# Optimization experiments

Measured on AMD Instinct MI355X. Metric: run time of the kernel, lower is better.

Reference implementation:

```python
import math
import jax
import jax.numpy as jnp
from jax import lax

D_MODEL = 1024
BATCH = 8
SEQ = 8192
DEPTH = 2
DEC_BATCH = 16
DEC_SEQ = 16
PAST_LEN = 1024

CHUNK = 64
N_EVEN = (DEPTH + 1) // 2
N_ODD = DEPTH // 2
RMS_EPS = 1e-6
L2_EPS = 1e-6

S5_WIDTH = D_MODEL // 2
S5_GROUP = 16
S5_GROUPS = S5_WIDTH // S5_GROUP
S5_P = 64

GDN_DK = 128
GDN_DV = 128
GDN_HEADS = (D_MODEL - S5_WIDTH) // GDN_DV
GDN_QK = GDN_HEADS * GDN_DK
GDN_V = GDN_HEADS * GDN_DV
GDN_CONV = 4
GDN_CONV_CH = 2 * GDN_QK + GDN_V

OFF_QKV = S5_WIDTH
OFF_Z = OFF_QKV + GDN_CONV_CH
OFF_B = OFF_Z + GDN_V
OFF_A = OFF_B + GDN_HEADS
IN_COLS = OFF_A + GDN_HEADS
D_MIX_AB = S5_WIDTH + GDN_V

SWA_HEADS = 16
SWA_KV_HEADS = 4
SWA_GROUPS = SWA_HEADS // SWA_KV_HEADS
SWA_HEAD_DIM = 64
WINDOW = 128
WIN_CHUNKS = -(-WINDOW // CHUNK)
KV_WIN = min(WINDOW, PAST_LEN)

D_FF = -(-8 * D_MODEL // (3 * 256)) * 256


def rmsnorm(x, w):
    xf = x.astype(jnp.float32)
    y = xf * lax.rsqrt(jnp.mean(xf * xf, axis=-1, keepdims=True) + RMS_EPS)
    return (y * w.astype(jnp.float32)).astype(x.dtype)


def l2norm(x):
    return x * lax.rsqrt(jnp.sum(x * x, axis=-1, keepdims=True) + L2_EPS)


def swiglu(h, w_gate, w_up, w_down):
    return (jax.nn.silu(h @ w_gate) * (h @ w_up)) @ w_down


def s5_mixer(u, x0_re, x0_im, lam_re, lam_im, log_dt, b_re, b_im, c_re, c_im, d, w_glu, b_glu, chunk):
    f32 = jnp.float32
    bsz, L, _ = u.shape
    n = L // chunk
    uf = u.astype(f32).reshape(bsz, L, S5_GROUPS, S5_GROUP)
    lam = lax.complex(lam_re.astype(f32), lam_im.astype(f32))
    dt = jnp.exp(log_dt.astype(f32))[:, None]
    lam_bar = jnp.exp(lam * dt)
    b_bar = ((lam_bar - 1.0) / lam)[..., None] * lax.complex(b_re.astype(f32), b_im.astype(f32))
    c = lax.complex(c_re.astype(f32), c_im.astype(f32))
    a_blk = jnp.broadcast_to(lam_bar, (bsz, chunk, S5_GROUPS, S5_P))

    def combine(e1, e2):
        a1, b1 = e1
        a2, b2 = e2
        return a1 * a2, a2 * b1 + b2

    def step(carry, u_blk):
        bu = jnp.einsum('gpc,btgc->btgp', b_bar, u_blk.astype(jnp.complex64))
        bu = bu.at[:, 0].add(lam_bar * carry)
        _, xs = lax.associative_scan(combine, (a_blk, bu), axis=1)
        y_blk = jnp.einsum('gcp,btgp->btgc', c, xs).real
        return xs[:, -1], y_blk

    x0 = lax.complex(x0_re.astype(f32), x0_im.astype(f32))
    u_blocks = jnp.moveaxis(uf.reshape(bsz, n, chunk, S5_GROUPS, S5_GROUP), 1, 0)
    x_last, y = lax.scan(step, x0, u_blocks)
    y = jnp.moveaxis(y, 0, 1).reshape(bsz, L, S5_GROUPS, S5_GROUP)
    y = y + d.astype(f32).reshape(S5_GROUPS, S5_GROUP) * uf
    y = y.reshape(bsz, L, S5_WIDTH).astype(u.dtype)
    z = jax.nn.gelu(y)
    out = z * jax.nn.sigmoid(z @ w_glu + b_glu)
    return out, x_last.real, x_last.imag


def causal_conv(x, buf, w):
    L = x.shape[1]
    xp = jnp.concatenate([buf.astype(x.dtype), x], axis=1)
    y = xp[:, 0:L] * w[0]
    for j in range(1, GDN_CONV):
        y = y + xp[:, j:j + L] * w[j]
    return y, xp[:, -(GDN_CONV - 1):]


def gated_delta_chunked(q, k, v, g, beta, s0, chunk):
    bsz, L, H, _ = q.shape
    n = L // chunk

    def blk(t):
        t = t.reshape((bsz, n, chunk, H) + t.shape[3:])
        return jnp.moveaxis(t, 3, 1)

    q, k, v, g, beta = blk(q), blk(k), blk(v), blk(g), blk(beta)
    gc = jnp.cumsum(g, axis=-1)
    idx = jnp.arange(chunk)
    incl = idx[:, None] >= idx[None, :]
    strict = idx[:, None] > idx[None, :]
    decay = jnp.exp(jnp.where(incl, gc[..., :, None] - gc[..., None, :], -jnp.inf))
    kb = k * beta[..., None]
    a_mat = jnp.where(strict, jnp.einsum('bhnid,bhnjd->bhnij', kb, k) * decay, 0.0)
    eye = jnp.eye(chunk, dtype=q.dtype)
    t_inv = lax.linalg.triangular_solve(a_mat + eye, jnp.broadcast_to(eye, a_mat.shape),
                                        left_side=True, lower=True, unit_diagonal=True)
    gexp = jnp.exp(gc)[..., None]
    u_val = t_inv @ (v * beta[..., None])
    w_key = t_inv @ (kb * gexp)
    q_dec = q * gexp
    attn = jnp.einsum('bhnid,bhnjd->bhnij', q, k) * decay
    k_dec = k * jnp.exp(gc[..., -1:] - gc)[..., None]
    g_last = jnp.exp(gc[..., -1])

    def step(s, xs):
        u_c, w_c, q_c, a_c, k_c, gl = xs
        v_new = u_c - w_c @ s
        o = q_c @ s + a_c @ v_new
        s = s * gl[..., None, None] + jnp.swapaxes(k_c, -1, -2) @ v_new
        return s, o

    xs = tuple(jnp.moveaxis(t, 2, 0) for t in (u_val, w_key, q_dec, attn, k_dec, g_last))
    s_fin, o = lax.scan(step, s0, xs)
    o = jnp.moveaxis(jnp.moveaxis(o, 0, 2), 1, 3).reshape(bsz, L, H, -1)
    return o, s_fin


def gdn_mixer(qkv, z, b, a, conv_buf, s0, conv_w, a_log, dt_bias, norm_w, chunk):
    f32 = jnp.float32
    bsz, L, _ = qkv.shape
    y, new_buf = causal_conv(qkv, conv_buf, conv_w)
    y = jax.nn.silu(y).astype(f32)
    q = l2norm(y[..., :GDN_QK].reshape(bsz, L, GDN_HEADS, GDN_DK)) * (GDN_DK ** -0.5)
    k = l2norm(y[..., GDN_QK:2 * GDN_QK].reshape(bsz, L, GDN_HEADS, GDN_DK))
    v = y[..., 2 * GDN_QK:].reshape(bsz, L, GDN_HEADS, GDN_DV)
    beta = jax.nn.sigmoid(b.astype(f32))
    g = -jnp.exp(a_log.astype(f32)) * jax.nn.softplus(a.astype(f32) + dt_bias.astype(f32))
    o, s_fin = gated_delta_chunked(q, k, v, g, beta, s0.astype(f32), chunk)
    o = rmsnorm(o, norm_w) * jax.nn.silu(z.astype(f32).reshape(bsz, L, GDN_HEADS, GDN_DV))
    return o.reshape(bsz, L, GDN_V).astype(qkv.dtype), s_fin, new_buf


def mixer_ab(h, x0_re, x0_im, s0, conv_buf, w_in, lam_re, lam_im, log_dt, b_re, b_im, c_re, c_im,
             d, w_glu, b_glu, conv_w, a_log, dt_bias, norm_w, w_out, chunk):
    proj = h @ w_in
    a_out, x_re, x_im = s5_mixer(proj[..., :OFF_QKV], x0_re, x0_im, lam_re, lam_im, log_dt,
                                 b_re, b_im, c_re, c_im, d, w_glu, b_glu, chunk)
    b_out, s_fin, new_buf = gdn_mixer(proj[..., OFF_QKV:OFF_Z], proj[..., OFF_Z:OFF_B],
                                      proj[..., OFF_B:OFF_A], proj[..., OFF_A:IN_COLS],
                                      conv_buf, s0, conv_w, a_log, dt_bias, norm_w, chunk)
    out = jnp.concatenate([a_out, b_out], axis=-1) @ w_out
    return out, x_re, x_im, s_fin, new_buf


def sink_softmax(scores, sinks):
    sk = jnp.broadcast_to(sinks.astype(jnp.float32).reshape(SWA_KV_HEADS, SWA_GROUPS, 1, 1),
                          scores.shape[:-1] + (1,))
    return jax.nn.softmax(jnp.concatenate([scores, sk], axis=-1), axis=-1)[..., :-1]


def swa_prompt(h, wq, wk, wv, sinks, wo):
    bsz, L, _ = h.shape
    n = L // CHUNK
    span = (WIN_CHUNKS + 1) * CHUNK
    q = (h @ wq).reshape(bsz, n, CHUNK, SWA_KV_HEADS, SWA_GROUPS, SWA_HEAD_DIM)
    k = (h @ wk).reshape(bsz, L, SWA_KV_HEADS, SWA_HEAD_DIM)
    v = (h @ wv).reshape(bsz, L, SWA_KV_HEADS, SWA_HEAD_DIM)
    pad = ((0, 0), (WIN_CHUNKS, 0), (0, 0), (0, 0), (0, 0))
    kp = jnp.pad(k.reshape(bsz, n, CHUNK, SWA_KV_HEADS, SWA_HEAD_DIM), pad)
    vp = jnp.pad(v.reshape(bsz, n, CHUNK, SWA_KV_HEADS, SWA_HEAD_DIM), pad)
    kband = jnp.concatenate([kp[:, j:j + n] for j in range(WIN_CHUNKS + 1)], axis=2)
    vband = jnp.concatenate([vp[:, j:j + n] for j in range(WIN_CHUNKS + 1)], axis=2)
    key_chunk = jnp.arange(n)[:, None] - WIN_CHUNKS + jnp.arange(span)[None, :] // CHUNK
    valid = key_chunk >= 0
    scores = jnp.einsum('bnqkgd,bnskd->bnkgqs', q, kband).astype(jnp.float32) * (SWA_HEAD_DIM ** -0.5)
    scores = jnp.where(valid[None, :, None, None, None, :], scores, -1e30)
    p = sink_softmax(scores, sinks).astype(vband.dtype)
    o = jnp.einsum('bnkgqs,bnskd->bnqkgd', p, vband).reshape(bsz, L, SWA_HEADS * SWA_HEAD_DIM)
    return o @ wo, k[:, -KV_WIN:], v[:, -KV_WIN:]


def swa_sample(h, cache_k, cache_v, wq, wk, wv, sinks, wo):
    bsz, L, _ = h.shape
    q = (h @ wq).reshape(bsz, L, SWA_KV_HEADS, SWA_GROUPS, SWA_HEAD_DIM)
    k_new = (h @ wk).reshape(bsz, L, SWA_KV_HEADS, SWA_HEAD_DIM)
    v_new = (h @ wv).reshape(bsz, L, SWA_KV_HEADS, SWA_HEAD_DIM)
    k_all = jnp.concatenate([cache_k.astype(k_new.dtype), k_new], axis=1)
    v_all = jnp.concatenate([cache_v.astype(v_new.dtype), v_new], axis=1)
    scores = jnp.einsum('bqkgd,bskd->bkgqs', q, k_all).astype(jnp.float32) * (SWA_HEAD_DIM ** -0.5)
    p = sink_softmax(scores, sinks).astype(v_all.dtype)
    o = jnp.einsum('bkgqs,bskd->bqkgd', p, v_all).reshape(bsz, L, SWA_HEADS * SWA_HEAD_DIM)
    return o @ wo, k_all[:, -KV_WIN:], v_all[:, -KV_WIN:]


def trunk(x, s5_re, s5_im, gdn_s, gdn_conv, kv_k, kv_v, p, is_prompt):
    chunk = CHUNK if is_prompt else x.shape[1]
    n_re, n_im, n_s, n_conv, n_k, n_v = [], [], [], [], [], []
# ... rest of the reference not shown
```

## Files before the change

kernel.hip:

```cpp
#include <hip/hip_runtime.h>
#include <hip/hip_cooperative_groups.h>
#include <cstdio>
namespace cg = cooperative_groups;

#define LAS __attribute__((address_space(3)))
typedef unsigned short bf16_t;
typedef short bf16x8 __attribute__((ext_vector_type(8)));
typedef short bf16x4 __attribute__((ext_vector_type(4)));
typedef float f32x4 __attribute__((ext_vector_type(4)));
typedef unsigned u32x4 __attribute__((ext_vector_type(4)));
typedef unsigned u32x2 __attribute__((ext_vector_type(2)));

constexpr int TP = 65536;
constexpr int TS = 256;
constexpr int T = TP + TS;
constexpr int DM = 1024;
constexpr int NCH = 4160;
constexpr int CRG = 4352;
constexpr int CRV = 4112;

constexpr size_t al256(size_t x) { return (x + 255) & ~(size_t)255; }
constexpr size_t WS_W1T = 0;
constexpr size_t WS_WGLU = WS_W1T + (size_t)2816 * 1024 * 2;
constexpr size_t WS_WOUT = WS_WGLU + (size_t)512 * 512 * 2;
// ... 360 lines not shown
    const float* b_re = p.in[15]; const float* b_im = p.in[16]; const float* c_re = p.in[17]; const float* c_im = p.in[18];
    bf16_t* kgt = (bf16_t*)(p.ws + WS_KGT) + (size_t)g * 256 * 384; bf16_t* ht = (bf16_t*)(p.ws + WS_HT) + (size_t)g * 256 * 256; float* lp16 = (float*)(p.ws + WS_LP16) + g * 128;
    if (tid < 64) { const int pp = tid; const double dt = exp((double)log_dt[g]); const double lr = (double)lam_re[g * 64 + pp], li = (double)lam_im[g * 64 + pp];
        for (int k = 0; k <= 16; ++k) { const double mg = exp(k * lr * dt), an = k * li * dt; const double cr = mg * cos(an), ci = mg * sin(an);
            LP[(k * 64 + pp) * 2] = (float)cr; LP[(k * 64 + pp) * 2 + 1] = (float)ci;
            if (k == 16) { lp16[pp * 2] = (float)cr; lp16[pp * 2 + 1] = (float)ci; }
            if (k == 1) { const double nr = cr - 1.0, ni = ci, dn = lr * lr + li * li; CF[pp * 2] = (float)((nr * lr + ni * li) / dn); CF[pp * 2 + 1] = (float)((ni * lr - nr * li) / dn); } } }
    __syncthreads();
    for (int e = tid; e < 1024; e += 512) { CR[e] = c_re[(size_t)g * 1024 + e]; CI[e] = c_im[(size_t)g * 1024 + e]; }
    for (int e = tid; e < 1024; e += 512) { const int pp = e >> 4; const float br = b_re[(size_t)g * 1024 + e], bi = b_im[(size_t)g * 1024 + e], fr_ = CF[pp * 2], fi_ = CF[pp * 2 + 1];
        BB[e * 2] = fr_ * br - fi_ * bi; BB[e * 2 + 1] = fr_ * bi + fi_ * br; }
    __syncthreads();
    for (int e = tid; e < 4096; e += 512) { const int k = e >> 8, c = (e >> 4) & 15, cp = e & 15; float s = 0.f;
#pragma unroll 8
        for (int pp = 0; pp < 64; ++pp) { const float cr = CR[c * 64 + pp], ci = CI[c * 64 + pp];
            const float lr = LP[(k * 64 + pp) * 2], li = LP[(k * 64 + pp) * 2 + 1], br = BB[(pp * 16 + cp) * 2], bi = BB[(pp * 16 + cp) * 2 + 1];
            const float mr = lr * br - li * bi, mi = lr * bi + li * br; s += cr * mr - ci * mi; }
        KL[e] = s; }
    __syncthreads();
    for (int e = tid; e < 256 * 384; e += 512) { const int n = e / 384, k = e - n * 384, t = n >> 4, c = n & 15; float v;
        if (k < 256) { const int s = k >> 4, cp = k & 15; v = (s <= t) ? KL[((t - s) * 16 + c) * 16 + cp] : 0.f; }
        else { const int pp = (k - 256) & 63; const float cr = CR[c * 64 + pp], ci = CI[c * 64 + pp];
            const float lr = LP[((t + 1) * 64 + pp) * 2], li = LP[((t + 1) * 64 + pp) * 2 + 1];
            v = (k < 320) ? (cr * lr - ci * li) : -(cr * li + ci * lr); }
        kgt[e] = f2bf(v); }
    for (int e = tid; e < 256 * 256; e += 512) { const int n = e >> 8, k = e & 255; float v = 0.f;
        if (n < 128) { const int pp = n & 63, s = k >> 4, cp = k & 15; const float lr = LP[((15 - s) * 64 + pp) * 2], li = LP[((15 - s) * 64 + pp) * 2 + 1], br = BB[(pp * 16 + cp) * 2], bi = BB[(pp * 16 + cp) * 2 + 1];
            v = (n < 64) ? (lr * br - li * bi) : (lr * bi + li * br); }
        ht[e] = f2bf(v); }
    __syncthreads();
}

__device__ __forceinline__ void phase0(KPR p, LAS unsigned char* lds) {
    const int tid = ltid(), G = gridDim.x, bx = blockIdx.x, lane = tid & 63, wid = tid >> 6;
    for (int g = bx; g < 32; g += G) s5_gen_group(p, g, lds);
    {
        const float* nf = p.in[9]; const float* nm = p.in[8];
        const int shift = (bx + G - (32 % G)) % G;
        for (int it = shift; it < 5840; it += G) {
            int t = it; WDesc d;
            if (t < 656) d = WDesc{p.in[11], 2568, 1024, 2568, 0, 0, (bf16_t*)(p.ws + WS_W1T), nullptr};
            else if ((t -= 656) < 64) d = WDesc{p.in[20], 512, 512, 512, 0, 0, (bf16_t*)(p.ws + WS_WGLU), nullptr};
            else if ((t -= 64) < 256) d = WDesc{p.in[26], 1024, 1024, 1024, 0, 0, (bf16_t*)(p.ws + WS_WOUT), nullptr};
            else if ((t -= 256) < 704) d = WDesc{p.in[32], 2816, 1024, 2816, 0, 1, (bf16_t*)(p.ws + WS_WF1_0), nf};
            else if ((t -= 704) < 704) d = WDesc{p.in[33], 2816, 1024, 2816, 128, 1, (bf16_t*)(p.ws + WS_WF1_0), nf};
            else if ((t -= 704) < 704) d = WDesc{p.in[34], 1024, 2816, 1024, 0, 0, (bf16_t*)(p.ws + WS_WFD_0), nullptr};
            else if ((t -= 704) < 256) d = WDesc{p.in[27], 1024, 1024, 1024, 0, 0, (bf16_t*)(p.ws + WS_WQKV), nm + 1024};
            else if ((t -= 256) < 64) d = WDesc{p.in[28], 256, 1024, 256, 1024, 0, (bf16_t*)(p.ws + WS_WQKV), nm + 1024};
            else if ((t -= 64) < 64) d = WDesc{p.in[29], 256, 1024, 256, 1280, 0, (bf16_t*)(p.ws + WS_WQKV), nm + 1024};
            else if ((t -= 64) < 256) d = WDesc{p.in[31], 1024, 1024, 1024, 0, 0, (bf16_t*)(p.ws + WS_WO), nullptr};
            else if ((t -= 256) < 704) d = WDesc{p.in[32] + (size_t)1024 * 2816, 2816, 1024, 2816, 0, 1, (bf16_t*)(p.ws + WS_WF1_1), nf + 1024};
            else if ((t -= 704) < 704) d = WDesc{p.in[33] + (size_t)1024 * 2816, 2816, 1024, 2816, 128, 1, (bf16_t*)(p.ws + WS_WF1_1), nf + 1024};
            else { t -= 704; d = WDesc{p.in[34] + (size_t)2816 * 1024, 1024, 2816, 1024, 0, 0, (bf16_t*)(p.ws + WS_WFD_1), nullptr}; }
            wt_tile(d, t, (LAS float*)lds);
        }
    }
    {
        bf16_t* h0 = (bf16_t*)(p.ws + WS_R1); const float* nw = p.in[8];
        f32x4 wv[4];
#pragma unroll
        for (int i = 0; i < 4; ++i) wv[i] = *(const f32x4*)(nw + lane * 4 + i * 256);
        for (int r0 = bx * 8 + wid; r0 < T; r0 += G * 8 * 4) {
            f32x4 v[4][4];
#pragma unroll
            for (int q = 0; q < 4; ++q) { const int r = r0 + q * G * 8; if (r < T) { const float* xp = (r < TP) ? p.in[0] + (size_t)r * 1024 : p.in[1] + (size_t)(r - TP) * 1024;
#pragma unroll
                for (int i = 0; i < 4; ++i) v[q][i] = *(const f32x4*)(xp + lane * 4 + i * 256); } else {
#pragma unroll
                for (int i = 0; i < 4; ++i) v[q][i] = (f32x4){0.f, 0.f, 0.f, 0.f}; } }
#pragma unroll
            for (int q = 0; q < 4; ++q) { const int r = r0 + q * G * 8; float s = 0.f;
#pragma unroll
                for (int i = 0; i < 4; ++i) s += (v[q][i][0] * v[q][i][0] + v[q][i][1] * v[q][i][1]) + (v[q][i][2] * v[q][i][2] + v[q][i][3] * v[q][i][3]);
#pragma unroll
                for (int o = 32; o >= 1; o >>= 1) s += __shfl_xor(s, o);
                const float rs = rsqrtf(s * (1.0f / 1024.0f) + 1e-6f);
                if (r < T) {
#pragma unroll
                    for (int i = 0; i < 4; ++i) { const f32x4 y = v[q][i] * rs * wv[i]; u32x2 w; w.x = cvt_pk_bf16(y[0], y[1]); w.y = cvt_pk_bf16(y[2], y[3]); *(u32x2*)(h0 + (size_t)r * 1024 + lane * 4 + i * 256) = w; } } }
        }
    }
    {
        const size_t gt = (size_t)bx * 512 + tid, gs = (size_t)G * 512;
        float* sq = (float*)(p.ws + WS_SUMSQ); for (size_t i = gt; i < (size_t)4 * T; i += gs) sq[i] = 0.f;
        unsigned* wpad = (unsigned*)(p.ws + WS_W1T + (size_t)2568 * 1024 * 2); for (size_t i = gt; i < (size_t)248 * 512; i += gs) wpad[i] = 0u;
        const float* ck = p.in[6]; const float* cv = p.in[7]; float* ok = p.out + O_SK; float* ov = p.out + O_SV;
        for (size_t i = gt; i < (size_t)16 * 112 * 256; i += gs) { const size_t b = i / (112 * 256), rem = i - b * (112 * 256); ok[b * 32768 + rem] = ck[b * 32768 + 4096 + rem]; ov[b * 32768 + rem] = cv[b * 32768 + 4096 + rem]; }
    }
}

struct GdnItem { int b, h, n, rowbase, ntok; bool samp; };
__device__ __forceinline__ GdnItem gdn_decode(int ch) { GdnItem it; it.samp = ch >= 4096;
    if (!it.samp) { it.b = ch >> 9; it.h = (ch >> 7) & 3; it.n = ch & 127; it.rowbase = it.b * 8192 + it.n * 64; it.ntok = 64; } else { const int s = ch - 4096; it.b = s >> 2; it.h = s & 3; it.n = 0; it.rowbase = TP + it.b * 16; it.ntok = 16; }
    return it; }
__device__ __forceinline__ void gdn_s1(KPR p, int ch, LAS unsigned char* buf, int t) {
    const GdnItem it = gdn_decode(ch); const int h = it.h, b = it.b, n = it.n, rowbase = it.rowbase, ntok = it.ntok; const bool samp = it.samp;
    LAS bf16_t* qn = (LAS bf16_t*)buf; LAS bf16_t* kn = qn + 64 * 136; LAS bf16_t* vv = kn + 64 * 136;
    const bf16_t* qkvraw = (const bf16_t*)(p.ws + WS_R2); const float* cw = p.in[22]; const float* cst = p.in[5];
    const int cg = t & 31, t0 = (t >> 5) * 8;
    u32x2 raw[3][11];
#pragma unroll
    for (int part = 0; part < 3; ++part) { const int cbase = part * 512 + h * 128 + cg * 4;
#pragma unroll
        for (int jj = 0; jj < 11; ++jj) { const int ti = t0 - 3 + jj, tabs = n * 64 + ti; raw[part][jj] = (u32x2){0u, 0u};
            if (ti < ntok) {
                if (tabs >= 0) raw[part][jj] = *(const u32x2*)(qkvraw + (size_t)(rowbase + ti) * 1536 + cbase);
                else if (samp) { const f32x4 f = *(const f32x4*)(cst + (size_t)(b * 3 + 3 + tabs) * 1536 + cbase); raw[part][jj].x = cvt_pk_bf16(f[0], f[1]); raw[part][jj].y = cvt_pk_bf16(f[2], f[3]); } } }
    }
#pragma unroll
    for (int part = 0; part < 3; ++part) {
        f32x4 xr[11]; f32x4 cwp[4];
#pragma unroll
        for (int j = 0; j < 4; ++j) cwp[j] = *(const f32x4*)(cw + j * 1536 + part * 512 + h * 128 + cg * 4);
#pragma unroll
        for (int jj = 0; jj < 11; ++jj) xr[jj] = (f32x4){bflo(raw[part][jj].x), bfhi(raw[part][jj].x), bflo(raw[part][jj].y), bfhi(raw[part][jj].y)};
        LAS bf16_t* dstm = (part == 0 ? qn : (part == 1 ? kn : vv)) + cg * 4;
        f32x4 y[8]; float ss[8];
#pragma unroll
        for (int tk = 0; tk < 8; ++tk) { const int tok = t0 + tk;
            y[tk] = xr[tk] * cwp[0] + xr[tk + 1] * cwp[1] + xr[tk + 2] * cwp[2] + xr[tk + 3] * cwp[3];
            if (tok >= ntok) y[tk] = (f32x4){0.f, 0.f, 0.f, 0.f};
#pragma unroll
            for (int e = 0; e < 4; ++e) y[tk][e] = silu_f(y[tk][e]);
            ss[tk] = (y[tk][0] * y[tk][0] + y[tk][1] * y[tk][1]) + (y[tk][2] * y[tk][2] + y[tk][3] * y[tk][3]); }
        if (part < 2) {
#pragma unroll
            for (int o = 1; o < 32; o <<= 1)
#pragma unroll
                for (int tk = 0; tk < 8; ++tk) ss[tk] += __shfl_xor(ss[tk], o); }
#pragma unroll
        for (int tk = 0; tk < 8; ++tk) { float sc = 1.0f;
            if (part < 2) { sc = rsqrtf(ss[tk] + 1e-6f); if (part == 0) sc *= 0.08838834764831845f; }
            u32x2 wv; wv.x = cvt_pk_bf16(y[tk][0] * sc, y[tk][1] * sc); wv.y = cvt_pk_bf16(y[tk][2] * sc, y[tk][3] * sc);
            *(LAS u32x2*)(dstm + (t0 + tk) * 136) = wv; }
    }
}
__device__ __forceinline__ void gdn_prep_phase(KPR p, LAS unsigned char* lds, int bx, int G) {
    const int tid = ltid(), lane = tid & 63, w = tid >> 6, fr = lane & 15, fq = lane >> 4;
    LAS float* Am = (LAS float*)(lds + 2 * 52224); LAS float* gcs = Am + 4096; LAS float* betas = gcs + 64; LAS float* egc = betas + 64;
    const float* gates = (const float*)(p.ws + WS_GATES);
    int ch = bx; if (ch >= NCH) return;
    if (tid >= 256) gdn_s1(p, ch, lds, tid - 256);
    for (int k = 0;; ++k) {
        LAS unsigned char* cur = lds + (k & 1) * 52224; LAS unsigned char* nxt = lds + ((k + 1) & 1) * 52224;
        LAS bf16_t* qn = (LAS bf16_t*)cur; LAS bf16_t* kn = qn + 64 * 136; LAS bf16_t* vv = kn + 64 * 136;
        const GdnItem it = gdn_decode(ch); const int h = it.h, rowbase = it.rowbase, ntok = it.ntok;
        unsigned char* cb = p.ws + WS_R3 + (size_t)ch * GDN_CH_BYTES;
        bf16_t* o_uT = (bf16_t*)cb; bf16_t* o_w = (bf16_t*)(cb + 16384); bf16_t* o_qd = (bf16_t*)(cb + 32768); bf16_t* o_kdT = (bf16_t*)(cb + 49152); bf16_t* o_attn = (bf16_t*)(cb + 65536);
        __syncthreads();
        if (tid < 64) { float gg = 0.f, be = 0.f;
            if (tid < ntok) { const float a = gates[(size_t)(rowbase + tid) * 8 + 4 + h], bb = gates[(size_t)(rowbase + tid) * 8 + h];
                const float xs = a + p.in[24][h]; const float sp = xs > 20.f ? xs : log1pf(expf(xs)); gg = -expf(p.in[23][h]) * sp; be = 1.0f / (1.0f + expf(-bb)); }
            float gc = gg;
#pragma unroll
            for (int o = 1; o < 64; o <<= 1) { const float v = __shfl_up(gc, o); if (lane >= o) gc += v; }
            gcs[tid] = gc; betas[tid] = be; egc[tid] = expf(gc);
            if (tid == 63) ((float*)(p.ws + WS_GL))[ch] = expf(gc); }
        __syncthreads();
        {
            const int rt = w & 3, kind = w >> 2; LAS bf16_t* am = kind ? qn : kn;
            bf16x8 af[4];
#pragma unroll
            for (int ks = 0; ks < 4; ++ks) af[ks] = *(const LAS bf16x8*)(am + (16 * rt + fr) * 136 + 32 * ks + 8 * fq);
#pragma unroll
            for (int ct = 0; ct < 4; ++ct) {
                f32x4 acc = (f32x4){0.f, 0.f, 0.f, 0.f};
                if (ct <= rt) {
#pragma unroll
                    for (int ks = 0; ks < 4; ++ks) { const bf16x8 bfr = *(const LAS bf16x8*)(kn + (16 * ct + fr) * 136 + 32 * ks + 8 * fq); acc = __builtin_amdgcn_mfma_f32_16x16x32_bf16(af[ks], bfr, acc, 0, 0, 0); } }
                const int col = 16 * ct + fr; const float gcc = gcs[col];
#pragma unroll
                for (int j = 0; j < 4; ++j) { const int row = 16 * rt + 4 * fq + j; const float dec = __expf(fminf(gcs[row] - gcc, 0.f));
                    if (kind == 0) Am[row * 64 + col] = (row > col) ? betas[row] * acc[j] * dec : 0.f;
                    else o_attn[row * 64 + col] = f2bf((row >= col) ? acc[j] * dec : 0.f); }
            }
        }
        __syncthreads();
        const int chn = ch + G;
        int vz = 0; asm volatile("" : "+v"(vz));
        if (tid < 256) {
            const int c = tid; const bool isu = c < 128; const int cc = isu ? c : c - 128; LAS bf16_t* srcm = isu ? vv : kn;
            LAS float* AmV = Am + vz; LAS float* beV = betas + vz; LAS float* egV = egc + vz;
            float X[64];
#pragma unroll
            for (int i = 0; i < 64; ++i) {
                float r = bf2f(srcm[i * 136 + cc]) * beV[i]; if (!isu) r *= egV[i];
                float pa[4] = {0.f, 0.f, 0.f, 0.f};
#pragma unroll
                for (int j4 = 0; j4 < (i + 3) / 4; ++j4) { const f32x4 a4 = *(const LAS f32x4*)(AmV + i * 64 + j4 * 4);
#pragma unroll
                    for (int jj = 0; jj < 4; ++jj) { if (j4 * 4 + jj < i) pa[jj] += a4[jj] * X[j4 * 4 + jj]; } }
                r -= (pa[0] + pa[1]) + (pa[2] + pa[3]);
                asm volatile("" : "+v"(r) :: "memory"); X[i] = r; }
            if (isu) {
#pragma unroll
                for (int i8 = 0; i8 < 8; ++i8) { u32x4 wv; wv.x = cvt_pk_bf16(X[i8 * 8], X[i8 * 8 + 1]); wv.y = cvt_pk_bf16(X[i8 * 8 + 2], X[i8 * 8 + 3]); wv.z = cvt_pk_bf16(X[i8 * 8 + 4], X[i8 * 8 + 5]); wv.w = cvt_pk_bf16(X[i8 * 8 + 6], X[i8 * 8 + 7]);
                    *(u32x4*)(o_uT + cc * 64 + i8 * 8) = wv; } }
            else {
#pragma unroll
                for (int i = 0; i < 64; ++i) o_w[i * 128 + cc] = f2bf(X[i]); }
        } else {
            const int c = tid - 256;
            LAS float* gcV = gcs + vz; LAS float* egV = egc + vz;
            if (c < 128) { const float gl_ = gcV[63];
#pragma unroll
                for (int i8 = 0; i8 < 8; ++i8) { float v[8];
#pragma unroll
                    for (int e = 0; e < 8; ++e) { const int tk = i8 * 8 + e; v[e] = bf2f(kn[tk * 136 + c]) * __expf(gl_ - gcV[tk]); }
                    u32x4 wv; wv.x = cvt_pk_bf16(v[0], v[1]); wv.y = cvt_pk_bf16(v[2], v[3]); wv.z = cvt_pk_bf16(v[4], v[5]); wv.w = cvt_pk_bf16(v[6], v[7]);
                    *(u32x4*)(o_kdT + c * 64 + i8 * 8) = wv; } }
            else { const int cc = c - 128;
#pragma unroll 8
                for (int i = 0; i < 64; ++i) o_qd[i * 128 + cc] = f2bf(bf2f(qn[i * 136 + cc]) * egV[i]); }
            if (chn < NCH) gdn_s1(p, chn, nxt, c);
        }
        if (chn >= NCH) break;
        ch = chn;
    }
    __syncthreads();
}

struct GFrag { bf16x8 Aw[4], Aq[4], Aa[2], Ak[2]; bf16x4 u[2]; float gl; };
__device__ __forceinline__ void gdn_load(GFrag& f, const unsigned char* ws, int ch, int w, int sl, int fr, int fq) {
    const unsigned char* cb = ws + WS_R3 + (size_t)ch * GDN_CH_BYTES;
    const bf16_t* uT = (const bf16_t*)cb; const bf16_t* wm = (const bf16_t*)(cb + 16384); const bf16_t* qd = (const bf16_t*)(cb + 32768); const bf16_t* kdT = (const bf16_t*)(cb + 49152); const bf16_t* at = (const bf16_t*)(cb + 65536);
    if (w < 4) {
#pragma unroll
        for (int ks = 0; ks < 4; ++ks) { f.Aw[ks] = *(const bf16x8*)(wm + (16 * w + fr) * 128 + 32 * ks + 8 * fq); f.Aq[ks] = *(const bf16x8*)(qd + (16 * w + fr) * 128 + 32 * ks + 8 * fq); }
#pragma unroll
        for (int k2 = 0; k2 < 2; ++k2) f.Aa[k2] = *(const bf16x8*)(at + (16 * w + fr) * 64 + 32 * k2 + 8 * fq);
#pragma unroll
        for (int dt = 0; dt < 2; ++dt) f.u[dt] = *(const bf16x4*)(uT + (sl * 32 + 16 * dt + fr) * 64 + 16 * w + 4 * fq);
    }
#pragma unroll
    for (int k2 = 0; k2 < 2; ++k2) f.Ak[k2] = *(const bf16x8*)(kdT + (16 * w + fr) * 64 + 32 * k2 + 8 * fq);
    f.gl = ((const float*)(ws + WS_GL))[ch];
}
__device__ __forceinline__ void gdn_step(const GFrag& cur, f32x4 (&accS)[2], LAS unsigned char* ST, LAS unsigned char* VN, bf16_t* gorow, int ntok, int w, int fr, int fq) {
    f32x4 accO[2];
    if (w < 4) {
        f32x4 accV[2];
#pragma unroll
        for (int dt = 0; dt < 2; ++dt) { accV[dt] = (f32x4){0.f, 0.f, 0.f, 0.f}; accO[dt] = (f32x4){0.f, 0.f, 0.f, 0.f}; }
#pragma unroll
        for (int ks = 0; ks < 4; ++ks)
#pragma unroll
            for (int dt = 0; dt < 2; ++dt) { const bf16x8 bs = *(const LAS bf16x8*)(ST + (16 * dt + fr) * 272 + (32 * ks + 8 * fq) * 2);
                accV[dt] = __builtin_amdgcn_mfma_f32_16x16x32_bf16(cur.Aw[ks], bs, accV[dt], 0, 0, 0); accO[dt] = __builtin_amdgcn_mfma_f32_16x16x32_bf16(cur.Aq[ks], bs, accO[dt], 0, 0, 0); }
#pragma unroll
        for (int dt = 0; dt < 2; ++dt) { const float v0 = bf2f((bf16_t)cur.u[dt][0]) - accV[dt][0], v1 = bf2f((bf16_t)cur.u[dt][1]) - accV[dt][1], v2 = bf2f((bf16_t)cur.u[dt][2]) - accV[dt][2], v3 = bf2f((bf16_t)cur.u[dt][3]) - accV[dt][3];
            u32x2 wv; wv.x = cvt_pk_bf16(v0, v1); wv.y = cvt_pk_bf16(v2, v3); *(LAS u32x2*)(VN + (16 * dt + fr) * 144 + (16 * w + 4 * fq) * 2) = wv; }
    }
    LDS_BARRIER();
    if (w < 4) {
#pragma unroll
        for (int dt = 0; dt < 2; ++dt) {
#pragma unroll
            for (int k2 = 0; k2 < 2; ++k2) { const bf16x8 bv = *(const LAS bf16x8*)(VN + (16 * dt + fr) * 144 + (32 * k2 + 8 * fq) * 2); accO[dt] = __builtin_amdgcn_mfma_f32_16x16x32_bf16(cur.Aa[k2], bv, accO[dt], 0, 0, 0); }
#pragma unroll
            for (int j = 0; j < 4; ++j) { const int tok = 16 * w + 4 * fq + j; if (tok < ntok) gorow[(size_t)tok * 512 + 16 * dt] = f2bf(accO[dt][j]); } }
    }
#pragma unroll
    for (int d2 = 0; d2 < 2; ++d2) { accS[d2] = accS[d2] * cur.gl;
#pragma unroll
        for (int k2 = 0; k2 < 2; ++k2) { const bf16x8 bv = *(const LAS bf16x8*)(VN + (16 * d2 + fr) * 144 + (32 * k2 + 8 * fq) * 2); accS[d2] = __builtin_amdgcn_mfma_f32_16x16x32_bf16(cur.Ak[k2], bv, accS[d2], 0, 0, 0); }
        u32x2 wv; wv.x = cvt_pk_bf16(accS[d2][0], accS[d2][1]); wv.y = cvt_pk_bf16(accS[d2][2], accS[d2][3]);
        *(LAS u32x2*)(ST + (16 * d2 + fr) * 272 + (16 * w + 4 * fq) * 2) = wv; }
    LDS_BARRIER();
}
__device__ __forceinline__ void gdn_chain_item(KPR p, int item, LAS unsigned char* lds) {
    const int tid = ltid(), lane = tid & 63, w = __builtin_amdgcn_readfirstlane(tid >> 6), fr = lane & 15, fq = lane >> 4;
    int bh, sl, nsteps, ch0, rowbase, h, ntok; float* sout; const float* sin = nullptr;
    if (item < 128) { bh = (item & 7) + 8 * (item >> 5); sl = (item >> 3) & 3; nsteps = 128;
        ch0 = bh * 128; rowbase = (bh >> 2) * 8192; h = bh & 3; ntok = 64; sout = p.out + O_PGDN + (size_t)bh * 16384; }
    else { const int j = item - 128; bh = j >> 2; sl = j & 3; nsteps = 1; ch0 = 4096 + bh; rowbase = TP + (bh >> 2) * 16; h = bh & 3; ntok = 16; sout = p.out + O_SGDN + (size_t)bh * 16384; sin = p.in[4] + (size_t)bh * 16384; }
    LAS unsigned char* ST = lds; LAS unsigned char* VN = lds + 32 * 272;
    bf16_t* go = (bf16_t*)(p.ws + WS_R4) + (size_t)rowbase * 512 + h * 128 + sl * 32 + fr;
    const unsigned char* ws = p.ws; const int last = nsteps - 1;
    f32x4 accS[2];
#pragma unroll
    for (int d2 = 0; d2 < 2; ++d2) {
#pragma unroll
        for (int j = 0; j < 4; ++j) accS[d2][j] = sin ? sin[(size_t)(16 * w + 4 * fq + j) * 128 + sl * 32 + 16 * d2 + fr] : 0.f;
        u32x2 wv; wv.x = cvt_pk_bf16(accS[d2][0], accS[d2][1]); wv.y = cvt_pk_bf16(accS[d2][2], accS[d2][3]);
        *(LAS u32x2*)(ST + (16 * d2 + fr) * 272 + (16 * w + 4 * fq) * 2) = wv; }
    GFrag f0, f1, f2;
    gdn_load(f0, ws, ch0, w, sl, fr, fq); gdn_load(f1, ws, ch0 + (1 < last ? 1 : last), w, sl, fr, fq);
    LDS_BARRIER();
#define CLAMPN(x) ((x) < last ? (x) : last)
    for (int n = 0; n < nsteps; n += 3) {
        gdn_load(f2, ws, ch0 + CLAMPN(n + 2), w, sl, fr, fq); __builtin_amdgcn_sched_barrier(0);
        gdn_step(f0, accS, ST, VN, go + (size_t)n * 64 * 512, ntok, w, fr, fq);
        if (n + 1 < nsteps) { gdn_load(f0, ws, ch0 + CLAMPN(n + 3), w, sl, fr, fq); __builtin_amdgcn_sched_barrier(0);
            gdn_step(f1, accS, ST, VN, go + (size_t)(n + 1) * 64 * 512, ntok, w, fr, fq); }
        if (n + 2 < nsteps) { gdn_load(f1, ws, ch0 + CLAMPN(n + 4), w, sl, fr, fq); __builtin_amdgcn_sched_barrier(0);
            gdn_step(f2, accS, ST, VN, go + (size_t)(n + 2) * 64 * 512, ntok, w, fr, fq); }
    }
#undef CLAMPN
#pragma unroll
    for (int d2 = 0; d2 < 2; ++d2)
#pragma unroll
        for (int j = 0; j < 4; ++j) sout[(size_t)(16 * w + 4 * fq + j) * 128 + sl * 32 + 16 * d2 + fr] = accS[d2][j];
    __syncthreads();
}

__device__ __forceinline__ void s5_scan_prompt(KPR p, int item) {
    const int idx = item * 512 + ltid(), pp = idx & 63, g = (idx >> 6) & 31, b = idx >> 11;
    const float* ss = (const float*)(p.ws + WS_R1) + ((size_t)g * CRG + b * 512) * 128; bf16_t* uc = (bf16_t*)(p.ws + WS_R5) + ((size_t)g * CRG + b * 512) * 384 + 256;
    const float* lp = (const float*)(p.ws + WS_LP16) + g * 128 + pp * 2; const float lr = lp[0], li = lp[1];
    float xr = 0.f, xi = 0.f;
    float sr[8], si[8], nr[8], ni[8];
#pragma unroll
    for (int k = 0; k < 8; ++k) { sr[k] = ss[(size_t)k * 128 + pp]; si[k] = ss[(size_t)k * 128 + 64 + pp]; }
    for (int n0 = 0; n0 < 512; n0 += 8) {
        const int nn = (n0 + 8 < 512) ? n0 + 8 : n0;
#pragma unroll
        for (int k = 0; k < 8; ++k) { nr[k] = ss[(size_t)(nn + k) * 128 + pp]; ni[k] = ss[(size_t)(nn + k) * 128 + 64 + pp]; }
#pragma unroll
        for (int k = 0; k < 8; ++k) { uc[(size_t)(n0 + k) * 384 + pp] = f2bf(xr); uc[(size_t)(n0 + k) * 384 + 64 + pp] = f2bf(xi);
            const float tr = lr * xr - li * xi + sr[k], ti = lr * xi + li * xr + si[k]; xr = tr; xi = ti; }
#pragma unroll
        for (int k = 0; k < 8; ++k) { sr[k] = nr[k]; si[k] = ni[k]; }
    }
    p.out[O_PS5RE + (size_t)(b * 32 + g) * 64 + pp] = xr; p.out[O_PS5IM + (size_t)(b * 32 + g) * 64 + pp] = xi;
}
__device__ __forceinline__ void s5_scan_sample(KPR p, int item) {
    const int idx = item * 512 + threadIdx.x, pp = idx & 63, g = (idx >> 6) & 31, b = idx >> 11;
    const size_t row = (size_t)g * CRG + 4096 + b;
    const float* ss = (const float*)(p.ws + WS_R1) + row * 128; bf16_t* uc = (bf16_t*)(p.ws + WS_R5) + row * 384 + 256;
    const float* lp = (const float*)(p.ws + WS_LP16) + g * 128 + pp * 2; const float lr = lp[0], li = lp[1];
    const float xr = p.in[2][(size_t)(b * 32 + g) * 64 + pp], xi = p.in[3][(size_t)(b * 32 + g) * 64 + pp];
    uc[pp] = f2bf(xr); uc[64 + pp] = f2bf(xi);
    p.out[O_SS5RE + (size_t)(b * 32 + g) * 64 + pp] = lr * xr - li * xi + ss[pp]; p.out[O_SS5IM + (size_t)(b * 32 + g) * 64 + pp] = lr * xi + li * xr + ss[64 + pp];
}

__device__ __forceinline__ void attn_item(KPR p, int item, LAS unsigned char* lds) {
    const int tid = ltid(), lane = tid & 63, w = __builtin_amdgcn_readfirstlane(tid >> 6), fr = lane & 15, fq = lane >> 4;
    const bf16_t* Q = (const bf16_t*)(p.ws + WS_R1); const bf16_t* KB = (const bf16_t*)(p.ws + WS_R5); const bf16_t* VB = KB + (size_t)T * 256; bf16_t* AO = (bf16_t*)(p.ws + WS_R2);
    LAS unsigned char* Ks = lds; LAS unsigned char* Vt = lds + 192 * 144;
    int kvh, qrow0, nq, nkt, nvalid; const bool samp = item >= 4096;
    if (!samp) { kvh = item & 3; const int c = (item >> 2) & 127, b = item >> 9; const int c0 = c >= 2 ? c - 2 : 0; qrow0 = b * 8192 + c * 64; nq = 64; nvalid = (c - c0 + 1) * 64; nkt = nvalid >> 4;
        const int krow0 = b * 8192 + c0 * 64;
        for (int e = tid; e < nvalid * 8; e += 512) { const int row = e >> 3, pc = e & 7;
// ... 158 lines not shown
                const float rs = rsqrtf(s * (1.0f / 128.0f) + 1e-6f);
                f32x4 y0, y1;
#pragma unroll
                for (int j = 0; j < 4; ++j) { y0[j] = o0[j] * rs * w0[j] * silu_f(z0[j]); y1[j] = o1[j] * rs * w1[j] * silu_f(z1[j]); }
                if (gi < (size_t)T * 4) *(u32x4*)(R1 + r * 1024 + 512 + h * 128 + l16 * 8) = pack8(y0, y1); } } }
    }
    PHASE_END
    SEAM(4);
    PHASE_BEGIN(5)
    if (IN(5)) { KPR p = *launder_kp(); pg8::Gemm g{ZS5, (const bf16_t*)(p.ws + WS_WGLU), 512, 512, 512}; pg8::StaticOrder S; S.init(T, 512, G, bx); EpiGlu E{ZS5, p.in[21], R1}; pg8::gemm_phase(lds, g, S, E); }
    PHASE_END
    SEAM(5);
    PHASE_BEGIN(6)
    if (IN(6)) { KPR p = *launder_kp(); pg8::Gemm g{R1, (const bf16_t*)(p.ws + WS_WOUT), 1024, 1024, 1024}; pg8::StaticOrder S; S.init(T, 1024, G, bx); EpiRes<true> E{p.in[0], p.in[1], XB, SUMSQ}; pg8::gemm_phase(lds, g, S, E); }
    PHASE_END
    SEAM(6);
    PHASE_BEGIN(7)
    if (IN(7)) { KPR p = *launder_kp(); pg8::Gemm g{XB, (const bf16_t*)(p.ws + WS_WF1_0), 1024, 1024, 1024}; pg8::StaticOrder S; S.init(T, 5632, G, bx); EpiFF E{SUMSQ, ACT}; pg8::gemm_phase(lds, g, S, E); }
    PHASE_END
    SEAM(7);
    PHASE_BEGIN(8)
    if (IN(8)) { KPR p = *launder_kp(); pg8::Gemm g{ACT, (const bf16_t*)(p.ws + WS_WFD_0), 2816, 2816, 2816}; pg8::StaticOrder S; S.init(T, 1024, G, bx); EpiRes<false> E{nullptr, nullptr, XB, SUMSQ + T}; pg8::gemm_phase(lds, g, S, E); }
    PHASE_END
    SEAM(8);
    PHASE_BEGIN(9)
    if (IN(9)) { KPR p = *launder_kp(); pg8::Gemm g{XB, (const bf16_t*)(p.ws + WS_WQKV), 1024, 1024, 1024}; pg8::StaticOrder S; S.init(T, 1536, G, bx);
        EpiQKV E{SUMSQ + T, R1, UCAT, UCAT + (size_t)T * 256, p.out + O_PK, p.out + O_PV, p.out + O_SK, p.out + O_SV}; pg8::gemm_phase(lds, g, S, E); }
    PHASE_END
    SEAM(9);
    PHASE_BEGIN(10)
    if (IN(10)) { KPR p = *launder_kp(); for (int it = bx; it < 4160; it += G) attn_item(p, it, lds); }
    PHASE_END
    SEAM(10);
    PHASE_BEGIN(11)
    if (IN(11)) { KPR p = *launder_kp(); pg8::Gemm g{R2, (const bf16_t*)(p.ws + WS_WO), 1024, 1024, 1024}; pg8::StaticOrder S; S.init(T, 1024, G, bx); EpiRes<false> E{nullptr, nullptr, XB, SUMSQ + 2 * T}; pg8::gemm_phase(lds, g, S, E); }
    PHASE_END
    SEAM(11);
    PHASE_BEGIN(12)
    if (IN(12)) { KPR p = *launder_kp(); pg8::Gemm g{XB, (const bf16_t*)(p.ws + WS_WF1_1), 1024, 1024, 1024}; pg8::StaticOrder S; S.init(T, 5632, G, bx); EpiFF E{SUMSQ + 2 * T, ACT}; pg8::gemm_phase(lds, g, S, E); }
    PHASE_END
    SEAM(12);
    PHASE_BEGIN(13)
    if (IN(13)) { KPR p = *launder_kp(); pg8::Gemm g{ACT, (const bf16_t*)(p.ws + WS_WFD_1), 2816, 2816, 2816}; pg8::StaticOrder S; S.init(T, 1024, G, bx); EpiRes<false> E{nullptr, nullptr, XB, SUMSQ + 3 * T}; pg8::gemm_phase(lds, g, S, E); }
    PHASE_END
    SEAM(13);
    PHASE_BEGIN(14)
    if (IN(14)) { KPR p = *launder_kp();
        const int tl_ = ltid(); const int lane = tl_ & 63, wid = tl_ >> 6; const float* nw = p.in[10]; const float* sq = SUMSQ + 3 * T;
        f32x4 wv[4];
#pragma unroll
        for (int i = 0; i < 4; ++i) wv[i] = *(const f32x4*)(nw + lane * 4 + i * 256);
        for (int r0 = bx * 8 + wid; r0 < T; r0 += G * 8 * 4) {
            u32x2 bw[4][4]; float rs[4];
#pragma unroll
            for (int q = 0; q < 4; ++q) { const int r = r0 + q * G * 8; rs[q] = 0.f;
#pragma unroll
                for (int i = 0; i < 4; ++i) bw[q][i] = (u32x2){0u, 0u};
                if (r < T) { rs[q] = sq[r]; const bf16_t* xs = XB + (size_t)r * 1024;
#pragma unroll
                    for (int i = 0; i < 4; ++i) bw[q][i] = *(const u32x2*)(xs + lane * 4 + i * 256); } }
#pragma unroll
            for (int q = 0; q < 4; ++q) { const int r = r0 + q * G * 8; if (r < T) { const float sc = rsqrtf(rs[q] * (1.0f / 1024.0f) + 1e-6f); float* xp = p.out + (size_t)r * 1024;
#pragma unroll
                for (int i = 0; i < 4; ++i) { const f32x4 v = (f32x4){bflo(bw[q][i].x), bfhi(bw[q][i].x), bflo(bw[q][i].y), bfhi(bw[q][i].y)}; *(f32x4*)(xp + lane * 4 + i * 256) = v * sc * wv[i]; } } }
        }
    }
    PHASE_END
#undef IN
#undef SEAM
}

extern "C" void kernel_launch(void* const* d_in, const int* in_sizes, int n_in, void* d_out, int out_size, void* d_ws, size_t ws_size, hipStream_t stream) {
    static int grid_blocks = 0;
    if (!grid_blocks) {
        int dev = 0, cus = 0, per_cu = 0;
        hipGetDevice(&dev);
        hipDeviceGetAttribute(&cus, hipDeviceAttributeMultiprocessorCount, dev);
        hipFuncSetAttribute((const void*)fwd_kernel, hipFuncAttributeMaxDynamicSharedMemorySize, LDS_BYTES);
        hipOccupancyMaxActiveBlocksPerMultiprocessor(&per_cu, (const void*)fwd_kernel, 512, LDS_BYTES);
        if (per_cu < 1) per_cu = 1;
        grid_blocks = cus * per_cu;
        if (ws_size < WS_END) fprintf(stderr, "kernel_launch: workspace too small: %zu < %zu\n", ws_size, (size_t)WS_END);
    }
    hipMemsetAsync((unsigned char*)d_ws + WS_BAR, 0, 256, stream);
    Params p{};
    for (int i = 0; i < 35; ++i) p.in[i] = (const float*)d_in[i];
    p.out = (float*)d_out; p.ws = (unsigned char*)d_ws; p.ph_lo = 0; p.ph_hi = PH_HI;
    void* args[] = {&p};
    hipError_t e = hipLaunchCooperativeKernel((const void*)fwd_kernel, dim3(grid_blocks), dim3(512), args, LDS_BYTES, stream);
    if (e != hipSuccess) fprintf(stderr, "cooperative launch failed: %s (grid %d)\n", hipGetErrorString(e), grid_blocks);
}
```

Before: 4.651 ms.

## Split GDN chain step across all waves and drop host barrier memset

In the GDN chunk chain, waves 0-3 now compute the value correction (W·S) while waves 4-7 compute the output path (Qd·S then A·V), rather than waves 0-3 doing both. Each wave holds fewer register fragments and the output MFMAs run on the formerly idle waves. In the stage-1 prep loop, the kdT/qd scaling moves from the second half of the block to the first half, leaving the second half only prefetching the next item. The host-side hipMemsetAsync of the barrier word is replaced by an in-kernel zero store in an early phase, which risks ordering problems with the grid barrier.

```diff
diff --git a/kernel.hip b/kernel.hip
--- a/kernel.hip
+++ b/kernel.hip
@@ -466,6 +466,7 @@
     }
     {
         const size_t gt = (size_t)bx * 512 + tid, gs = (size_t)G * 512;
+        if (gt == 0) *(unsigned*)(p.ws + WS_BAR) = 0u;
         float* sq = (float*)(p.ws + WS_SUMSQ); for (size_t i = gt; i < (size_t)4 * T; i += gs) sq[i] = 0.f;
         unsigned* wpad = (unsigned*)(p.ws + WS_W1T + (size_t)2568 * 1024 * 2); for (size_t i = gt; i < (size_t)248 * 512; i += gs) wpad[i] = 0u;
         const float* ck = p.in[6]; const float* cv = p.in[7]; float* ok = p.out + O_SK; float* ov = p.out + O_SV;
@@ -583,19 +584,19 @@
             else {
 #pragma unroll
                 for (int i = 0; i < 64; ++i) o_w[i * 128 + cc] = f2bf(X[i]); }
-        } else {
-            const int c = tid - 256;
-            LAS float* gcV = gcs + vz; LAS float* egV = egc + vz;
-            if (c < 128) { const float gl_ = gcV[63];
+            { LAS float* gcV = gcs + vz; LAS float* egV2 = egc + vz;
+              if (c < 128) { const float gl_ = gcV[63];
 #pragma unroll
                 for (int i8 = 0; i8 < 8; ++i8) { float v[8];
 #pragma unroll
                     for (int e = 0; e < 8; ++e) { const int tk = i8 * 8 + e; v[e] = bf2f(kn[tk * 136 + c]) * __expf(gl_ - gcV[tk]); }
                     u32x4 wv; wv.x = cvt_pk_bf16(v[0], v[1]); wv.y = cvt_pk_bf16(v[2], v[3]); wv.z = cvt_pk_bf16(v[4], v[5]); wv.w = cvt_pk_bf16(v[6], v[7]);
                     *(u32x4*)(o_kdT + c * 64 + i8 * 8) = wv; } }
-            else { const int cc = c - 128;
+              else { const int cq = c - 128;
 #pragma unroll 8
-                for (int i = 0; i < 64; ++i) o_qd[i * 128 + cc] = f2bf(bf2f(qn[i * 136 + cc]) * egV[i]); }
+                for (int i = 0; i < 64; ++i) o_qd[i * 128 + cq] = f2bf(bf2f(qn[i * 136 + cq]) * egV2[i]); } }
+        } else {
+            const int c = tid - 256;
             if (chn < NCH) gdn_s1(p, chn, nxt, c);
         }
         if (chn >= NCH) break;
@@ -604,45 +605,44 @@
     __syncthreads();
 }
 
-struct GFrag { bf16x8 Aw[4], Aq[4], Aa[2], Ak[2]; bf16x4 u[2]; float gl; };
+struct GFrag { bf16x8 A1[4], A2[2], Ak[2]; float gl; };
 __device__ __forceinline__ void gdn_load(GFrag& f, const unsigned char* ws, int ch, int w, int sl, int fr, int fq) {
     const unsigned char* cb = ws + WS_R3 + (size_t)ch * GDN_CH_BYTES;
-    const bf16_t* uT = (const bf16_t*)cb; const bf16_t* wm = (const bf16_t*)(cb + 16384); const bf16_t* qd = (const bf16_t*)(cb + 32768); const bf16_t* kdT = (const bf16_t*)(cb + 49152); const bf16_t* at = (const bf16_t*)(cb + 65536);
-    if (w < 4) {
-#pragma unroll
-        for (int ks = 0; ks < 4; ++ks) { f.Aw[ks] = *(const bf16x8*)(wm + (16 * w + fr) * 128 + 32 * ks + 8 * fq); f.Aq[ks] = *(const bf16x8*)(qd + (16 * w + fr) * 128 + 32 * ks + 8 * fq); }
-#pragma unroll
-        for (int k2 = 0; k2 < 2; ++k2) f.Aa[k2] = *(const bf16x8*)(at + (16 * w + fr) * 64 + 32 * k2 + 8 * fq);
-#pragma unroll
-        for (int dt = 0; dt < 2; ++dt) f.u[dt] = *(const bf16x4*)(uT + (sl * 32 + 16 * dt + fr) * 64 + 16 * w + 4 * fq);
-    }
+    const bf16_t* kdT = (const bf16_t*)(cb + 49152);
+    const bool vp = w < 4; const int tt = w & 3;
+    const bf16_t* p1 = (const bf16_t*)(cb + (vp ? 16384 : 32768)) + (16 * tt + fr) * 128 + 8 * fq;
+    const bf16_t* p2 = vp ? (const bf16_t*)cb + (sl * 32 + fr) * 64 + 16 * tt + 4 * fq : (const bf16_t*)(cb + 65536) + (16 * tt + fr) * 64 + 8 * fq;
+    const int st2 = vp ? 16 * 64 : 32;
+#pragma unroll
+    for (int ks = 0; ks < 4; ++ks) f.A1[ks] = *(const bf16x8*)(p1 + 32 * ks);
+#pragma unroll
+    for (int k2 = 0; k2 < 2; ++k2) f.A2[k2] = *(const bf16x8*)(p2 + st2 * k2);
 #pragma unroll
     for (int k2 = 0; k2 < 2; ++k2) f.Ak[k2] = *(const bf16x8*)(kdT + (16 * w + fr) * 64 + 32 * k2 + 8 * fq);
     f.gl = ((const float*)(ws + WS_GL))[ch];
 }
 __device__ __forceinline__ void gdn_step(const GFrag& cur, f32x4 (&accS)[2], LAS unsigned char* ST, LAS unsigned char* VN, bf16_t* gorow, int ntok, int w, int fr, int fq) {
-    f32x4 accO[2];
-    if (w < 4) {
-        f32x4 accV[2];
-#pragma unroll
-        for (int dt = 0; dt < 2; ++dt) { accV[dt] = (f32x4){0.f, 0.f, 0.f, 0.f}; accO[dt] = (f32x4){0.f, 0.f, 0.f, 0.f}; }
-#pragma unroll
-        for (int ks = 0; ks < 4; ++ks)
-#pragma unroll
-            for (int dt = 0; dt < 2; ++dt) { const bf16x8 bs = *(const LAS bf16x8*)(ST + (16 * dt + fr) * 272 + (32 * ks + 8 * fq) * 2);
-                accV[dt] = __builtin_amdgcn_mfma_f32_16x16x32_bf16(cur.Aw[ks], bs, accV[dt], 0, 0, 0); accO[dt] = __builtin_amdgcn_mfma_f32_16x16x32_bf16(cur.Aq[ks], bs, accO[dt], 0, 0, 0); }
-#pragma unroll
-        for (int dt = 0; dt < 2; ++dt) { const float v0 = bf2f((bf16_t)cur.u[dt][0]) - accV[dt][0], v1 = bf2f((bf16_t)cur.u[dt][1]) - accV[dt][1], v2 = bf2f((bf16_t)cur.u[dt][2]) - accV[dt][2], v3 = bf2f((bf16_t)cur.u[dt][3]) - accV[dt][3];
-            u32x2 wv; wv.x = cvt_pk_bf16(v0, v1); wv.y = cvt_pk_bf16(v2, v3); *(LAS u32x2*)(VN + (16 * dt + fr) * 144 + (16 * w + 4 * fq) * 2) = wv; }
-    }
+    const bool vp = w < 4; const int tt = w & 3;
+    f32x4 acc[2];
+#pragma unroll
+    for (int dt = 0; dt < 2; ++dt) acc[dt] = (f32x4){0.f, 0.f, 0.f, 0.f};
+#pragma unroll
+    for (int ks = 0; ks < 4; ++ks)
+#pragma unroll
+        for (int dt = 0; dt < 2; ++dt) { const bf16x8 bs = *(const LAS bf16x8*)(ST + (16 * dt + fr) * 272 + (32 * ks + 8 * fq) * 2);
+            acc[dt] = __builtin_amdgcn_mfma_f32_16x16x32_bf16(cur.A1[ks], bs, acc[dt], 0, 0, 0); }
+    if (vp) {
+#pragma unroll
+        for (int dt = 0; dt < 2; ++dt) { const float v0 = bf2f((bf16_t)cur.A2[dt][0]) - acc[dt][0], v1 = bf2f((bf16_t)cur.A2[dt][1]) - acc[dt][1], v2 = bf2f((bf16_t)cur.A2[dt][2]) - acc[dt][2], v3 = bf2f((bf16_t)cur.A2[dt][3]) - acc[dt][3];
+            u32x2 wv; wv.x = cvt_pk_bf16(v0, v1); wv.y = cvt_pk_bf16(v2, v3); *(LAS u32x2*)(VN + (16 * dt + fr) * 144 + (16 * tt + 4 * fq) * 2) = wv; } }
     LDS_BARRIER();
-    if (w < 4) {
+    if (!vp) {
 #pragma unroll
         for (int dt = 0; dt < 2; ++dt) {
 #pragma unroll
-            for (int k2 = 0; k2 < 2; ++k2) { const bf16x8 bv = *(const LAS bf16x8*)(VN + (16 * dt + fr) * 144 + (32 * k2 + 8 * fq) * 2); accO[dt] = __builtin_amdgcn_mfma_f32_16x16x32_bf16(cur.Aa[k2], bv, accO[dt], 0, 0, 0); }
-#pragma unroll
-            for (int j = 0; j < 4; ++j) { const int tok = 16 * w + 4 * fq + j; if (tok < ntok) gorow[(size_t)tok * 512 + 16 * dt] = f2bf(accO[dt][j]); } }
+            for (int k2 = 0; k2 < 2; ++k2) { const bf16x8 bv = *(const LAS bf16x8*)(VN + (16 * dt + fr) * 144 + (32 * k2 + 8 * fq) * 2); acc[dt] = __builtin_amdgcn_mfma_f32_16x16x32_bf16(cur.A2[k2], bv, acc[dt], 0, 0, 0); }
+#pragma unroll
+            for (int j = 0; j < 4; ++j) { const int tok = 16 * tt + 4 * fq + j; if (tok < ntok) gorow[(size_t)tok * 512 + 16 * dt] = f2bf(acc[dt][j]); } }
     }
 #pragma unroll
     for (int d2 = 0; d2 < 2; ++d2) { accS[d2] = accS[d2] * cur.gl;
@@ -967,7 +967,6 @@
         grid_blocks = cus * per_cu;
         if (ws_size < WS_END) fprintf(stderr, "kernel_launch: workspace too small: %zu < %zu\n", ws_size, (size_t)WS_END);
     }
-    hipMemsetAsync((unsigned char*)d_ws + WS_BAR, 0, 256, stream);
     Params p{};
     for (int i = 0; i < 35; ++i) p.in[i] = (const float*)d_in[i];
     p.out = (float*)d_out; p.ws = (unsigned char*)d_ws; p.ph_lo = 0; p.ph_hi = PH_HI;
```

Result: no change. 4.625 ms (-0.6%).
